# Kernel tuning notes

Hardware: AMD Instinct MI355X
Metric: run time of the kernel (lower is better)

## Reference

```python
"""Hybrid bidirectional encoder trunk: DEPTH layers, each with two parallel token mixers
(windowed GQA with sink logits, differential attention) merged by per-channel sigmoid
gates, followed by a gated MLP with a centred depthwise convolution.

Inputs:  x (BATCH, SEQ, D_MODEL) float32 plus per-layer parameters stacked on a leading
         DEPTH axis and one T5 relative-position bias table (N_BUCKETS, HA + HB) shared by
         all layers.
Output:  (BATCH, SEQ, D_MODEL)
"""
import math
import jax, jax.numpy as jnp
from jax import lax
import numpy as np

D_MODEL = 1024
BATCH = 8
SEQ = 2048
DEPTH = 4

HEAD_DIM = 64
HA = 8
KV_A = 2
G_A = HA // KV_A
HB = 4
WA = HA * HEAD_DIM
WB = HB * 2 * HEAD_DIM
WINDOW = 128
BLK = 128
QBLK = 128
N_BUCKETS = 32
MAX_DIST = 128
D_FF = 2816
CONV_WIDTH = 3
EPS = 1e-6
QA_W, KA_W, VA_W = WA, KV_A * HEAD_DIM, KV_A * HEAD_DIM
QB_W, KB_W, VB_W = HB * 2 * HEAD_DIM, HB * 2 * HEAD_DIM, HB * 2 * HEAD_DIM
IN_W = QA_W + KA_W + VA_W + QB_W + KB_W + VB_W


def rms_norm(x, g):
    xf = x.astype(jnp.float32)
    y = xf * lax.rsqrt(jnp.mean(xf * xf, axis=-1, keepdims=True) + EPS)
    return (y * g.astype(jnp.float32)).astype(x.dtype)


def t5_bucket(rel):
    """Bidirectional T5 bucket of relative position rel = key_pos - query_pos (int32)."""
    half = N_BUCKETS // 2
    max_exact = half // 2
    ret = jnp.where(rel > 0, half, 0)
    n = jnp.abs(rel)
    nf = jnp.maximum(n, 1).astype(jnp.float32)
    large = max_exact + (jnp.log(nf / max_exact) / math.log(MAX_DIST / max_exact)
                         * (half - max_exact)).astype(jnp.int32)
    large = jnp.minimum(large, half - 1)
    return ret + jnp.where(n < max_exact, n, large)


def windowed_gqa(q, k, v, sink, bias_tab):
    """q (B,S,HA,hd), k/v (B,S,KV_A,hd), sink (HA,), bias_tab (N_BUCKETS,HA) -> (B,S,WA)."""
    B, S = q.shape[0], q.shape[1]
    nb = S // BLK
    qb = q.reshape(B, nb, BLK, KV_A, G_A, HEAD_DIM)

    def band(t):
        tp = jnp.pad(t, ((0, 0), (BLK, BLK), (0, 0), (0, 0))).reshape(B, nb + 2, BLK, KV_A, HEAD_DIM)
        return jnp.concatenate([tp[:, :-2], tp[:, 1:-1], tp[:, 2:]], axis=2)

    kw, vw = band(k), band(v)
    s = jnp.einsum('bnqkgd,bnskd->bnkgqs', qb, kw).astype(jnp.float32) * (HEAD_DIM ** -0.5)
    rel = jnp.arange(3 * BLK)[None, :] - BLK - jnp.arange(BLK)[:, None]
    kpos = (jnp.arange(nb)[:, None] - 1) * BLK + jnp.arange(3 * BLK)[None, :]
    valid = (jnp.abs(rel) <= WINDOW)[None] & ((kpos >= 0) & (kpos < S))[:, None, :]
    bias = bias_tab[t5_bucket(rel)].astype(jnp.float32).transpose(2, 0, 1)
    s = s + bias.reshape(KV_A, G_A, BLK, 3 * BLK)
    s = jnp.where(valid[None, :, None, None], s, -jnp.inf)
    sink_col = jnp.broadcast_to(sink.astype(jnp.float32).reshape(1, 1, KV_A, G_A, 1, 1),
                                s.shape[:-1] + (1,))
    p = jax.nn.softmax(jnp.concatenate([s, sink_col], axis=-1), axis=-1)[..., :-1]
    o = jnp.einsum('bnkgqs,bnskd->bnqkgd', p.astype(v.dtype), vw)
    return o.reshape(B, S, WA)


def diff_attention(q, k, v, lam, lam_init, subln_g, bias_tab):
    """q/k (B,S,HB,2,hd), v (B,S,HB,2hd), lam scalar, bias_tab (N_BUCKETS,HB) -> (B,S,WB)."""
    B, S = q.shape[0], q.shape[1]
    nb = S // QBLK
    qblocks = q.reshape(B, nb, QBLK, HB, 2, HEAD_DIM).transpose(1, 0, 2, 3, 4, 5)
    kpos = jnp.arange(S)

    def one_block(args):
        qb, i = args
        qpos = i * QBLK + jnp.arange(QBLK)
        bias = bias_tab[t5_bucket(kpos[None, :] - qpos[:, None])].astype(jnp.float32)
        bias = bias.transpose(2, 0, 1)
        s = jnp.einsum('bqhcd,bkhcd->bhcqk', qb, k).astype(jnp.float32) * (HEAD_DIM ** -0.5)
        p = jax.nn.softmax(s + bias[None, :, None], axis=-1)
        a = p[:, :, 0] - lam * p[:, :, 1]
        return jnp.einsum('bhqk,bkhe->bqhe', a.astype(v.dtype), v)

    o = lax.map(one_block, (qblocks, jnp.arange(nb)))
    o = o.transpose(1, 0, 2, 3, 4).reshape(B, S, HB, 2 * HEAD_DIM)
    o = rms_norm(o, subln_g) * (1.0 - lam_init)
    return o.reshape(B, S, WB)


def dwconv_centred(u, w, b):
    """u (B,S,C), w (CONV_WIDTH,C), b (C,): centred depthwise conv over positions."""
    S = u.shape[1]
    pad = CONV_WIDTH // 2
    up = jnp.pad(u, ((0, 0), (pad, pad), (0, 0)))
    out = b
    for j in range(CONV_WIDTH):
        out = out + up[:, j:j + S] * w[j]
    return out


def setup_inputs(seed: int = 0) -> dict:
    key = jax.random.key(seed)
    ks = jax.random.split(key, 24)
    f32 = jnp.float32
    nrm = lambda k, shape, s: jax.random.normal(k, shape, f32) * s
    L, D = DEPTH, D_MODEL
    return {
        "x": nrm(ks[0], (BATCH, SEQ, D), 1.0),
        "ln1_g": 1.0 + nrm(ks[1], (L, D), 0.02),
        "w_in": nrm(ks[2], (L, D, IN_W), D ** -0.5),
        "qn_a": 1.0 + nrm(ks[3], (L, HEAD_DIM), 0.02),
        "kn_a": 1.0 + nrm(ks[4], (L, HEAD_DIM), 0.02),
        "sink": nrm(ks[5], (L, HA), 0.5),
        "qn_b": 1.0 + nrm(ks[6], (L, HEAD_DIM), 0.02),
        "kn_b": 1.0 + nrm(ks[7], (L, HEAD_DIM), 0.02),
        "lam_q1": nrm(ks[8], (L, HEAD_DIM), 0.1),
        "lam_k1": nrm(ks[9], (L, HEAD_DIM), 0.1),
        "lam_q2": nrm(ks[10], (L, HEAD_DIM), 0.1),
        "lam_k2": nrm(ks[11], (L, HEAD_DIM), 0.1),
        "subln_g": 1.0 + nrm(ks[12], (L, 2 * HEAD_DIM), 0.02),
        "rel_bias": nrm(ks[13], (N_BUCKETS, HA + HB), 0.5),
        "w_gate": nrm(ks[14], (L, D, 2 * D), D ** -0.5),
        "b_gate": nrm(ks[15], (L, 2 * D), 0.02),
        "w_a_proj": nrm(ks[16], (L, WA, D), WA ** -0.5),
        "w_b_proj": nrm(ks[17], (L, WB, D), WB ** -0.5),
        "w_o": nrm(ks[18], (L, D, D), D ** -0.5),
        "ln2_g": 1.0 + nrm(ks[19], (L, D), 0.02),
        "w_up": nrm(ks[20], (L, D, 2 * D_FF), D ** -0.5),
        "conv_w": nrm(ks[21], (L, CONV_WIDTH, 2 * D_FF), CONV_WIDTH ** -0.5),
        "conv_b": nrm(ks[22], (L, 2 * D_FF), 0.02),
        "w_down": nrm(ks[23], (L, D_FF, D), D_FF ** -0.5),
    }


def reference(x, ln1_g, w_in, qn_a, kn_a, sink, qn_b, kn_b, lam_q1, lam_k1, lam_q2, lam_k2,
              subln_g, rel_bias, w_gate, b_gate, w_a_proj, w_b_proj, w_o, ln2_g, w_up,
              conv_w, conv_b, w_down):
    B, S, D = x.shape
    bias_a, bias_b = rel_bias[:, :HA], rel_bias[:, HA:]
    cuts = np.cumsum([QA_W, KA_W, VA_W, QB_W, KB_W]).tolist()
    for l in range(DEPTH):
        h = rms_norm(x, ln1_g[l])
        z = h @ w_in[l]
        zqa, zka, zva, zqb, zkb, zvb = jnp.split(z, cuts, axis=-1)
        q_a = rms_norm(zqa.reshape(B, S, HA, HEAD_DIM), qn_a[l])
        k_a = rms_norm(zka.reshape(B, S, KV_A, HEAD_DIM), kn_a[l])
        v_a = zva.reshape(B, S, KV_A, HEAD_DIM)
        o_a = windowed_gqa(q_a, k_a, v_a, sink[l], bias_a)
        q_b = rms_norm(zqb.reshape(B, S, HB, 2, HEAD_DIM), qn_b[l])
        k_b = rms_norm(zkb.reshape(B, S, HB, 2, HEAD_DIM), kn_b[l])
        v_b = zvb.reshape(B, S, HB, 2 * HEAD_DIM)
        lam_init = 0.8 - 0.6 * math.exp(-0.3 * l)
        lam = (jnp.exp(jnp.sum(lam_q1[l].astype(jnp.float32) * lam_k1[l].astype(jnp.float32)))
               - jnp.exp(jnp.sum(lam_q2[l].astype(jnp.float32) * lam_k2[l].astype(jnp.float32)))
               + lam_init)
        o_b = diff_attention(q_b, k_b, v_b, lam, lam_init, subln_g[l], bias_b)
        gates = jax.nn.sigmoid(h @ w_gate[l] + b_gate[l])
        g_a, g_b = gates[..., :D], gates[..., D:]
        mix = g_a * (o_a @ w_a_proj[l]) + g_b * (o_b @ w_b_proj[l])
        x = x + mix @ w_o[l]
        h2 = rms_norm(x, ln2_g[l])
        u = dwconv_centred(h2 @ w_up[l], conv_w[l], conv_b[l])
        val, gate = u[..., :D_FF], u[..., D_FF:]
        x = x + (jax.nn.silu(gate) * val) @ w_down[l]
    return x
```

## Files before the change

### kernel.hip

```cpp
#include <hip/hip_runtime.h>
#include <cstdio>
#include <cstdint>
#include <cmath>
#define MK_EDUP 0

namespace nv {
typedef unsigned short bf16;
constexpr int D = 1024, B = 8, S = 2048, T = B * S, L = 4;
constexpr int HA = 8, KVA = 2, HB = 4, HD = 64;
constexpr int INW = 2304, GW = 2048, ZG = INW + GW;
constexpr int FF = 2816, FF2 = 2 * FF;
constexpr int C_QA = 0, C_KA = 512, C_VA = 640, C_QB = 768, C_KB = 1280, C_VB = 1792, C_G = 2304;
constexpr float EPS = 1e-6f;
constexpr float LOG2E = 1.4426950408889634f;
constexpr float C2 = 0.125f * LOG2E;

__device__ __forceinline__ float bf2f(bf16 v) { return __uint_as_float(((unsigned)v) << 16); }
__device__ __forceinline__ bf16 f2bf(float f) { unsigned u = __float_as_uint(f); return (bf16)((u + 0x7fffu + ((u >> 16) & 1u)) >> 16); }
__device__ __forceinline__ float ldf(const float* p) { return *p; }
__device__ __forceinline__ float ldf(const bf16* p) { return bf2f(*p); }

__device__ __forceinline__ int t5_bucket(int rel) {
    const int n = rel < 0 ? -rel : rel; int v;
    if (n < 8) v = n; else if (n < 12) v = 8; else if (n < 16) v = 9; else if (n < 23) v = 10; else if (n < 32) v = 11;
// ... 611 lines not shown
            P[0][kb] = __builtin_amdgcn_mfma_f32_16x16x32_bf16(k0_, qr[0][0], ci0_, 0, 0, 0); P[1][kb] = __builtin_amdgcn_mfma_f32_16x16x32_bf16(k0_, qr[1][0], ci1_, 0, 0, 0); \
            P[0][kb] = __builtin_amdgcn_mfma_f32_16x16x32_bf16(k1_, qr[0][1], P[0][kb], 0, 0, 0); P[1][kb] = __builtin_amdgcn_mfma_f32_16x16x32_bf16(k1_, qr[1][1], P[1][kb], 0, 0, 0); } } while (0)
#define ATT_DECIDE(P, t, first) do { const int kb_ = (t) * 64; \
        if (!ISB || !((kb_ - qrow0 - 31 >= 91) || (kb_ + 63 - qrow0 <= -91))) { \
            ALAS const float* lp = lut + (kb_ - (qrow0 + c16) + 256 + 4 * g); \
            _Pragma("unroll") for (int qb = 0; qb < 2; ++qb) { float lv_[16]; \
                _Pragma("unroll") for (int kb = 0; kb < 4; ++kb) _Pragma("unroll") for (int r = 0; r < 4; ++r) lv_[4 * kb + r] = lp[16 * kb - 16 * qb + r]; \
                _Pragma("unroll") for (int kb = 0; kb < 4; ++kb) _Pragma("unroll") for (int r = 0; r < 4; ++r) P[qb][kb][r] += lv_[4 * kb + r]; } } \
        float rm0_ = MX3(MX3(P[0][0][0], P[0][0][1], P[0][0][2]), P[0][0][3], P[0][1][0]), rm1_ = MX3(MX3(P[1][0][0], P[1][0][1], P[1][0][2]), P[1][0][3], P[1][1][0]); \
        rm0_ = MX3(MX3(rm0_, P[0][1][1], P[0][1][2]), P[0][1][3], P[0][2][0]); rm1_ = MX3(MX3(rm1_, P[1][1][1], P[1][1][2]), P[1][1][3], P[1][2][0]); \
        rm0_ = MX3(MX3(rm0_, P[0][2][1], P[0][2][2]), P[0][2][3], P[0][3][0]); rm1_ = MX3(MX3(rm1_, P[1][2][1], P[1][2][2]), P[1][2][3], P[1][3][0]); \
        rm0_ = MX3(MX3(rm0_, P[0][3][1], P[0][3][2]), P[0][3][3], rm0_); rm1_ = MX3(MX3(rm1_, P[1][3][1], P[1][3][2]), P[1][3][3], rm1_); \
        if ((first) || __any(__builtin_fmaxf(rm0_, rm1_) > THR)) { \
            const float f0_ = g4_max(rm0_), f1_ = g4_max(rm1_); \
            const float dl0 = (first) ? f0_ : __builtin_fmaxf(f0_, 0.f), dl1 = (first) ? f1_ : __builtin_fmaxf(f1_, 0.f); \
            mhat[0] += dl0; mhat[1] += dl1; \
            _Pragma("unroll") for (int kb = 0; kb < 4; ++kb) { P[0][kb] -= dl0; P[1][kb] -= dl1; } \
            if (!(first)) { const float s0_ = __builtin_amdgcn_exp2f(-dl0), s1_ = __builtin_amdgcn_exp2f(-dl1); lsum[0] *= s0_; lsum[1] *= s1_; \
                _Pragma("unroll") for (int d = 0; d < NDVB; ++d) { o[0][d] *= s0_; o[1][d] *= s1_; } } } } while (0)
#define ATT_FINISH(P) do { \
        _Pragma("unroll") for (int qb = 0; qb < 2; ++qb) { float sa_ = 0.f; \
            _Pragma("unroll") for (int kb = 0; kb < 4; ++kb) _Pragma("unroll") for (int r = 0; r < 4; ++r) { P[qb][kb][r] = __builtin_amdgcn_exp2f(P[qb][kb][r]); sa_ += P[qb][kb][r]; } \
            lsum[qb] += sa_; \
            _Pragma("unroll") for (int s_ = 0; s_ < 2; ++s_) pw[qb][s_] = (u32x4){cvtpk(P[qb][2 * s_][0], P[qb][2 * s_][1]), cvtpk(P[qb][2 * s_][2], P[qb][2 * s_][3]), cvtpk(P[qb][2 * s_ + 1][0], P[qb][2 * s_ + 1][1]), cvtpk(P[qb][2 * s_ + 1][2], P[qb][2 * s_ + 1][3])}; } } while (0)
#define ATT_LDV2(dst, s_, d0_) do { _Pragma("unroll") for (int dd = 0; dd < 2; ++dd) { ALAS const unsigned char* a_ = vp + (s_) * 32 * VROW + ((((d0_) + dd) ^ vsw) * 32); dst[2 * dd] = vtr(a_); dst[2 * dd + 1] = vtr(a_ + 16 * VROW); } } while (0)
#define ATT_PV2(src, s_, d0_) do { __builtin_amdgcn_s_setprio(1); _Pragma("unroll") for (int dd = 0; dd < 2; ++dd) { \
            const bf16x8 vf_ = (bf16x8){src[2 * dd][0], src[2 * dd][1], src[2 * dd][2], src[2 * dd][3], src[2 * dd + 1][0], src[2 * dd + 1][1], src[2 * dd + 1][2], src[2 * dd + 1][3]}; \
            o[0][(d0_) + dd] = __builtin_amdgcn_mfma_f32_16x16x32_bf16(vf_, __builtin_bit_cast(bf16x8, pw[0][s_]), o[0][(d0_) + dd], 0, 0, 0); \
            o[1][(d0_) + dd] = __builtin_amdgcn_mfma_f32_16x16x32_bf16(vf_, __builtin_bit_cast(bf16x8, pw[1][s_]), o[1][(d0_) + dd], 0, 0, 0); } __builtin_amdgcn_s_setprio(0); } while (0)
#define ATT_PV(so) do { ALAS const unsigned char* vp = lds + (so) + vfo; s16x4 va[4], vb[4]; constexpr int NG_ = NDVB / 2; \
        ATT_LDV2(va, 0, 0); ATT_SB(); \
        _Pragma("unroll") for (int k_ = 0; k_ < 2 * NG_; k_ += 2) { \
            ATT_LDV2(vb, (k_ + 1) / NG_, 2 * ((k_ + 1) % NG_)); ATT_SB(); \
            ATT_PV2(va, k_ / NG_, 2 * (k_ % NG_)); ATT_SB(); \
            if (k_ + 2 < 2 * NG_) { ATT_LDV2(va, (k_ + 2) / NG_, 2 * ((k_ + 2) % NG_)); ATT_SB(); } \
            ATT_PV2(vb, (k_ + 1) / NG_, 2 * ((k_ + 1) % NG_)); ATT_SB(); } } while (0)
#define ATT_SLOT(i) (ISB ? (((i) % 3) * BUF) : ((i) * BUF))
#define ATT_STEP(i, PC, PP) do { \
        if (ISB) { asm volatile("s_waitcnt vmcnt(0)" ::: "memory"); __syncthreads(); if ((i) + 1 < nt) ATT_ISSUE(ATT_SLOT((i) + 1)); } \
        ATT_QK(PC, kt0 + (i), ATT_SLOT(i)); ATT_SB(); \
        ATT_FINISH(PP); ATT_SB(); \
        ATT_PV(ATT_SLOT((i) - 1)); ATT_SB(); \
        ATT_DECIDE(PC, kt0 + (i), false); ATT_SB(); } while (0)
    f32x4 pA[2][4], pB[2][4];
    if (ISB) { ATT_ISSUE(0); asm volatile("s_waitcnt vmcnt(0)" ::: "memory"); __syncthreads(); if (nt > 1) ATT_ISSUE(BUF); }
    else {
#pragma unroll 1
        for (int i = 0; i < nt; ++i) ATT_ISSUE(i * BUF);
        asm volatile("s_waitcnt vmcnt(0)" ::: "memory"); __syncthreads();
    }
    ATT_QK(pA, kt0, 0); ATT_SB();
    ATT_DECIDE(pA, kt0, true); ATT_SB();
    int i = 1;
#pragma unroll 1
    for (; i + 1 < nt; i += 2) {
        ATT_STEP(i, pB, pA);
        ATT_STEP(i + 1, pA, pB);
    }
    if (i < nt) {
        ATT_STEP(i, pB, pA);
        ATT_FINISH(pB); ATT_SB(); ATT_PV(ATT_SLOT(nt - 1));
    } else {
        ATT_FINISH(pA); ATT_SB(); ATT_PV(ATT_SLOT(nt - 1));
    }
#undef ATT_ISSUE
#undef ATT_SB
#undef ATT_QK
#undef ATT_DECIDE
#undef ATT_FINISH
#undef ATT_LDV2
#undef ATT_PV2
#undef ATT_PV
#undef ATT_SLOT
#undef ATT_STEP
    float inv[2];
#pragma unroll
    for (int qb = 0; qb < 2; ++qb) { float l_ = g4_sum(lsum[qb]); if (!ISB) l_ += __builtin_amdgcn_exp2f(sink2 - mhat[qb]); inv[qb] = 1.0f / l_; }
    constexpr int DVE = ISB ? 128 : 64, SPITCH = DVE * 2 + 8;
    bf16* obase = odry ? odry + (rowbase + qrow0) * D + (ISB ? (512 + head * 128) : (head * 64)) : zg + (rowbase + qrow0) * ZG + (ISB ? (C_QB + head * 128) : (C_QA + head * 64));
    const size_t opitch = odry ? D : ZG;
    ALAS unsigned char* stg = lds + (ISB ? qsub * 16384 : wid * 4608);
#define ATT_OUT() do { asm volatile("s_waitcnt lgkmcnt(0)" ::: "memory"); \
        constexpr int LPR = DVE / 8, RPI = 64 / LPR; \
        _Pragma("unroll") for (int i_ = 0; i_ < 32 / RPI; ++i_) { const int row_ = i_ * RPI + lane / LPR, ch_ = lane % LPR; \
            const u32x2 a_ = *(ALAS const u32x2*)(stg + row_ * SPITCH + ch_ * 16), b_ = *(ALAS const u32x2*)(stg + row_ * SPITCH + ch_ * 16 + 8); \
            *(u32x4*)(obase + (size_t)row_ * opitch + ch_ * 8) = (u32x4){a_.x, a_.y, b_.x, b_.y}; } } while (0)
    if (ISB) {
        __syncthreads();
        ALAS float* cs = (ALAS float*)lds;
        if (map == 1) {
#pragma unroll
            for (int qb = 0; qb < 2; ++qb) { const float sc = -lam * inv[qb];
#pragma unroll
                for (int d = 0; d < NDVB; ++d)
#pragma unroll
                    for (int r = 0; r < 4; ++r) cs[(qsub * 64 + (qb * NDVB + d) * 4 + r) * 64 + lane] = o[qb][d][r] * sc; } }
        __syncthreads();
        if (map == 0) {
            float rstd[2];
#pragma unroll
            for (int qb = 0; qb < 2; ++qb) { float q = 0.f;
#pragma unroll
                for (int d = 0; d < NDVB; ++d)
#pragma unroll
                    for (int r = 0; r < 4; ++r) { const float v = o[qb][d][r] * inv[qb] + cs[(qsub * 64 + (qb * NDVB + d) * 4 + r) * 64 + lane]; o[qb][d][r] = v; q += v * v; }
                rstd[qb] = rsqrtf(g4_sum(q) * (1.0f / 128.0f) + EPS); }
            asm volatile("s_waitcnt lgkmcnt(0)" ::: "memory");
#pragma unroll
            for (int qb = 0; qb < 2; ++qb)
#pragma unroll
                for (int d = 0; d < NDVB; ++d) { const int dv0 = 16 * d + 4 * g; const f32x4 gv = *(ALAS const f32x4*)(gt + dv0);
                    u32x2 w; w.x = cvtpk(o[qb][d][0] * rstd[qb] * gv[0], o[qb][d][1] * rstd[qb] * gv[1]); w.y = cvtpk(o[qb][d][2] * rstd[qb] * gv[2], o[qb][d][3] * rstd[qb] * gv[3]);
                    *(ALAS u32x2*)(stg + (16 * qb + c16) * SPITCH + dv0 * 2) = w; }
            ATT_OUT();
        }
    } else {
        __syncthreads();
#pragma unroll
        for (int qb = 0; qb < 2; ++qb)
#pragma unroll
            for (int d = 0; d < NDVB; ++d) { const int dv0 = 16 * d + 4 * g;
                u32x2 w; w.x = cvtpk(o[qb][d][0] * inv[qb], o[qb][d][1] * inv[qb]); w.y = cvtpk(o[qb][d][2] * inv[qb], o[qb][d][3] * inv[qb]);
                *(ALAS u32x2*)(stg + (16 * qb + c16) * SPITCH + dv0 * 2) = w; }
        ATT_OUT();
    }
#undef ATT_OUT
    __syncthreads();
}
#undef MX3
}

#ifndef MK_VAR
#define MK_VAR 0
#endif
#define MK_DUP 0
#define MK_DSEL 0
namespace mk {
using namespace nv;
constexpr int NWAVES = 8;
constexpr size_t MiB = 1u << 20;
constexpr size_t WS_CTL = 0, CTL_ZERO_BYTES = 1 * MiB;
constexpr size_t WS_LUT = 512 * 1024;
constexpr size_t WS_SS = 1 * MiB;
constexpr size_t WS_XB = 6 * MiB;
constexpr size_t WS_ZG = 38 * MiB;
constexpr size_t WS_A = 38 * MiB;
constexpr size_t WS_YB = 126 * MiB;
constexpr size_t WS_MIX = 174 * MiB;
constexpr size_t WS_W = 206 * MiB;
constexpr size_t WL_IN = 0, WL_A = (size_t)ZG * D, WL_B = WL_A + (size_t)D * 512, WL_O = WL_B + (size_t)D * 512, WL_UP = WL_O + (size_t)D * D, WL_DN = WL_UP + (size_t)FF2 * D, WL_END = WL_DN + (size_t)D * FF;
constexpr size_t WS_END = 322 * MiB;
static_assert(WS_W + 4 * WL_END * 2 <= WS_END && WS_YB + (size_t)64 * 4 * FF2 * 4 <= WS_MIX && WS_A + (size_t)T * FF * 2 <= WS_YB, "d_ws map");
constexpr int CW_Q = 2048;
constexpr int CW_BAR = 4096;
constexpr int N_PHASES = 1 + 6 * L;
constexpr int RING_OFF = 0, RING_BYTES = 131072, LDSCTL_OFF = RING_BYTES, MISC_OFF = LDSCTL_OFF + 320;
constexpr int LDS_BYTES = 149504;
static_assert(pg8::RTAB_OFF + 8192 <= LDS_BYTES && MISC_OFF + 128 <= pg8::XOFF, "LDS map");

#define GAS __attribute__((address_space(1)))
#define LAS __attribute__((address_space(3)))
typedef unsigned v4u __attribute__((ext_vector_type(4)));
typedef float f32x4 __attribute__((ext_vector_type(4)));
typedef GAS unsigned gu32;
#define RLX_AGENT __ATOMIC_RELAXED, __HIP_MEMORY_SCOPE_AGENT
#define LDS_WAIT() asm volatile("s_waitcnt lgkmcnt(0)" ::: "memory")
#define VM_WAIT() asm volatile("s_waitcnt vmcnt(0)" ::: "memory")
__device__ __forceinline__ unsigned f2bfu(float f) { unsigned u = __builtin_bit_cast(unsigned, f); return (u + 0x7fffu + ((u >> 16) & 1u)) >> 16; }
__device__ __forceinline__ unsigned pk2(float lo, float hi) { return f2bfu(lo) | (f2bfu(hi) << 16); }

#define XB_TMO      128
#define XB_XCNT(j)  (256  + 64 * (j))
#define XB_XSUB(j)  (1280 + 64 * (j))
#define XB_XGEN(j)  (2304 + 64 * (j))
#define XB_TOP      3328
#define XB_TOPGEN   3392
#define XCD_BAR_WORDS 3456
#define XB_SPIN_CAP (1u << 18)

__device__ __forceinline__ unsigned xb_ld(unsigned* p)              { return __hip_atomic_load(p, __ATOMIC_RELAXED, __HIP_MEMORY_SCOPE_AGENT); }
__device__ __forceinline__ unsigned xb_add(unsigned* p, unsigned v) { return __hip_atomic_fetch_add(p, v, __ATOMIC_RELAXED, __HIP_MEMORY_SCOPE_AGENT); }
__device__ __forceinline__ unsigned xb_xcc_id() { return (unsigned)__builtin_amdgcn_s_getreg((3 << 11) | 20) & 0xFu; }
#define XB_SPIN(cond, bar) do { unsigned _sp = 0; while (cond) { __builtin_amdgcn_s_sleep(1); \
    if ((++_sp & 255u) == 0u) { if (xb_ld(&(bar)[XB_TMO])) break; if (_sp > XB_SPIN_CAP) { atomicAdd(&(bar)[XB_TMO], 1u); break; } } } } while (0)

struct XcdBarrier {
    unsigned* bar; unsigned x;
    volatile LAS unsigned* st;
};

__device__ __forceinline__ XcdBarrier xcd_barrier_post(unsigned* bar, volatile LAS unsigned* st) {
    XcdBarrier b; b.bar = bar; b.x = xb_xcc_id(); b.st = st;
    if (threadIdx.x == 0) (void)xb_add(&bar[XB_XCNT(b.x)], 1u);
    return b;
}
__device__ __forceinline__ void xcd_barrier_complete(unsigned* bar, unsigned x, unsigned& nloc, unsigned& nx) {
    const unsigned G = gridDim.x * gridDim.y * gridDim.z;
    unsigned sum, cnt, mine, sp = 0u;
    for (;;) {
        sum = 0u; cnt = 0u; mine = 0u;
#pragma unroll
        for (unsigned j = 0; j < 16; ++j) { const unsigned c = xb_ld(&bar[XB_XCNT(j)]); sum += c; cnt += (c > 0u) ? 1u : 0u; mine = (j == x) ? c : mine; }
        if (sum == G) break;
        __builtin_amdgcn_s_sleep(1);
        if ((++sp & 255u) == 0u) { if (xb_ld(&bar[XB_TMO])) break; if (sp > XB_SPIN_CAP) { atomicAdd(&bar[XB_TMO], 1u); break; } }
    }
    nloc = mine > 0u ? mine : 1u; nx = cnt > 0u ? cnt : 1u;
}

__device__ __forceinline__ void xcd_barrier(const XcdBarrier& b) {
    asm volatile("s_waitcnt vmcnt(0)" ::: "memory");
    __syncthreads();
    if (threadIdx.x == 0) {
        unsigned* bar = b.bar;
        __builtin_amdgcn_s_waitcnt(0);
        unsigned nloc = b.st[0], nx = b.st[1];
        if (nloc == 0u) { xcd_barrier_complete(bar, b.x, nloc, nx); b.st[0] = nloc; b.st[1] = nx; }
        const unsigned old = xb_add(&bar[XB_XSUB(b.x)], 1u);
        const unsigned gen = old / nloc;
        if (old + 1u == (gen + 1u) * nloc) {
            __builtin_amdgcn_fence(__ATOMIC_RELEASE, "agent");
            asm volatile("s_waitcnt vmcnt(0)" ::: "memory");
            const unsigned og = xb_add(&bar[XB_TOP], 1u);
            const unsigned tg = og / nx;
            if (og + 1u == (tg + 1u) * nx) xb_add(&bar[XB_TOPGEN], 1u);
            else XB_SPIN(xb_ld(&bar[XB_TOPGEN]) == tg, bar);
            __builtin_amdgcn_fence(__ATOMIC_ACQUIRE, "agent");
            xb_add(&bar[XB_XGEN(b.x)], 1u);
            asm volatile("s_waitcnt vmcnt(0)" ::: "memory");
        } else {
            XB_SPIN(xb_ld(&bar[XB_XGEN(b.x)]) == gen, bar);
            __builtin_amdgcn_fence(__ATOMIC_ACQUIRE, "agent");
            asm volatile("s_waitcnt vmcnt(0)" ::: "memory");
        }
    }
    __syncthreads();
}


struct Args { const float* in[24]; float* out; unsigned char* ws; int ph_lo, ph_hi, li, pad; };

__device__ __forceinline__ void p0_transpose_item(const float* __restrict__ W, int ldw, int K, int k0, int n0, bf16* __restrict__ WT, int vrow0, const float* __restrict__ gain, LAS float* scr, int lane) {
    f32x4 v[8];
    const float* wp = W + (size_t)(k0 + (lane >> 3)) * ldw + n0 + 4 * (lane & 7);
#pragma unroll
    for (int i = 0; i < 8; ++i) v[i] = __builtin_nontemporal_load((const f32x4*)(wp + (size_t)(8 * i) * ldw));
    if (gain) {
#pragma unroll
        for (int i = 0; i < 8; ++i) v[i] *= gain[k0 + 8 * i + (lane >> 3)];
    }
#pragma unroll
    for (int i = 0; i < 8; ++i) { LAS float* d = scr + (8 * i + (lane >> 3)) * 33 + 4 * (lane & 7); d[0] = v[i].x; d[1] = v[i].y; d[2] = v[i].z; d[3] = v[i].w; }
    LDS_WAIT(); asm volatile("" ::: "memory");
    const int c = lane & 7;
#pragma unroll
    for (int j = 0; j < 4; ++j) { const int n = (lane >> 3) + 8 * j; const LAS float* s = scr + (8 * c) * 33 + n;
        v4u o; o.x = pk2(s[0 * 33], s[1 * 33]); o.y = pk2(s[2 * 33], s[3 * 33]); o.z = pk2(s[4 * 33], s[5 * 33]); o.w = pk2(s[6 * 33], s[7 * 33]);
        *(GAS v4u*)(WT + (size_t)(vrow0 + n) * K + k0 + 8 * c) = o; }
    LDS_WAIT(); asm volatile("" ::: "memory");
}
__device__ __forceinline__ int vrow_in(int c) { const int pn = c >> 8, cr = c & 255, wc = cr >> 6, bj = (cr >> 5) & 1; return pn * 256 + bj * 128 + wc * 32; }
__device__ __forceinline__ int vrow_up(int c) { const int gs = c >= FF ? 1 : 0, cc = c - gs * FF, pn = cc >> 7, wc = (cc >> 5) & 3; return pn * 256 + gs * 128 + wc * 32; }

__global__ void __launch_bounds__(NWAVES * 64, 2) skel_fwd(Args args) {
    extern __shared__ __attribute__((aligned(16))) unsigned char lds_raw[];
    LAS unsigned char* lds = (LAS unsigned char*)lds_raw;
    volatile LAS unsigned* MISC = (volatile LAS unsigned*)(lds + MISC_OFF);
    const int G = gridDim.x; int vcu; { const int bx = blockIdx.x; vcu = (G % 8 == 0) ? (bx % 8) * (G / 8) + bx / 8 : bx; }
    unsigned char* ws = args.ws;
    gu32* ctl = (gu32*)(ws + WS_CTL);
    float* ss = (float*)(ws + WS_SS); bf16* xb = (bf16*)(ws + WS_XB); bf16* zg = (bf16*)(ws + WS_ZG); bf16* abuf = (bf16*)(ws + WS_A); float* yb = (float*)(ws + WS_YB);
    bf16* mix = (bf16*)(ws + WS_MIX); bf16* wbase = (bf16*)(ws + WS_W); float* xf = args.out;
    float* lutg = (float*)(ws + WS_LUT);
    for (int u = threadIdx.x; u < (LDS_BYTES - LDSCTL_OFF) / 4; u += NWAVES * 64) ((LAS unsigned*)(lds + LDSCTL_OFF))[u] = 0u;
    __syncthreads();
    XcdBarrier bar = xcd_barrier_post((unsigned*)(ctl + CW_BAR) + args.li * XCD_BAR_WORDS, MISC + 8);

#pragma unroll 1
    for (int ph = args.ph_lo; ph < args.ph_hi; ++ph) {
        const int l = ph > 0 ? (ph - 1) / 6 : 0, p = ph > 0 ? (ph - 1) % 6 + 1 : 0;
        bf16* wl = wbase + (size_t)l * WL_END;
        float* ss1 = ss + (size_t)((2 * l) & 3) * T * 16; float* ss2 = ss + (size_t)((2 * l + 1) & 3) * T * 16; float* ss3 = (l + 1 < L) ? ss + (size_t)((2 * l + 2) & 3) * T * 16 : nullptr;
#ifndef MK_ONLY
#define MK_ONLY 0x7f
#endif
        const int dupp = ((args.pad >> 8) & 0xff) - 1;
#pragma unroll 1
        for (int rep = (p == dupp) ? 0 : 1; rep < 2; ++rep) {
        if (p == 0 && (MK_ONLY & 1)) {
            int tid0 = threadIdx.x; asm volatile("" : "+v"(tid0));
            const int lane0 = tid0 & 63, wave = __builtin_amdgcn_readfirstlane(tid0 >> 6);
            LAS float* scr = (LAS float*)(lds + RING_OFF + wave * 16384);
            const int gw = vcu * NWAVES + wave, NGW = G * NWAVES;
            constexpr int I_IN = (D / 64) * (INW / 32), I_G = (D / 64) * (GW / 32), I_A = (512 / 64) * (D / 32), I_O = (D / 64) * (D / 32), I_UP = (D / 64) * (FF2 / 32), I_DN = (FF / 64) * (D / 32);
            constexpr int I_LAYER = I_IN + I_G + 2 * I_A + I_O + I_UP + I_DN;
            for (int i = gw * 64 + lane0; i < 12 * att::LUT_STRIDE; i += NGW * 64) { const int hh = i / att::LUT_STRIDE, j = i - hh * att::LUT_STRIDE, rel = j - 256, ar = rel < 0 ? -rel : rel;
                float v = 0.f; if (j <= 512) v = (hh < 8 && ar > 128) ? att::NEG : args.in[13][t5_bucket(rel) * 12 + hh] * LOG2E;
                lutg[i] = v; }
            for (int m = gw; m < T; m += 2 * NGW) {
                const int m2 = m + NGW;
                const GAS f32x4* xr = (const GAS f32x4*)(args.in[0] + (size_t)m * D) + lane0; const GAS f32x4* xr2 = (const GAS f32x4*)(args.in[0] + (size_t)m2 * D) + lane0;
                GAS unsigned long long* o8 = (GAS unsigned long long*)(xb + (size_t)m * D) + lane0; GAS unsigned long long* o82 = (GAS unsigned long long*)(xb + (size_t)m2 * D) + lane0;
                f32x4 va[4], vb[4];
#pragma unroll
                for (int j = 0; j < 4; ++j) { va[j] = xr[64 * j]; vb[j] = xr2[64 * j]; }
                float s = 0.f, s2 = 0.f;
#pragma unroll
                for (int j = 0; j < 4; ++j) { const f32x4 v = va[j], w = vb[j]; s += (v.x * v.x + v.y * v.y) + (v.z * v.z + v.w * v.w); s2 += (w.x * w.x + w.y * w.y) + (w.z * w.z + w.w * w.w);
                    o8[64 * j] = (unsigned long long)pk2(v.x, v.y) | ((unsigned long long)pk2(v.z, v.w) << 32); o82[64 * j] = (unsigned long long)pk2(w.x, w.y) | ((unsigned long long)pk2(w.z, w.w) << 32); }
                s = wave_sum(s); s2 = wave_sum(s2);
                ss16_store(ss, m, s, lane0); ss16_store(ss, m2, s2, lane0);
            }
        } else if (p == 1 && (MK_ONLY & 2)) {
            pg8::SchedStd S; S.init(xb, D, wl + WL_IN, D, T, ZG - 256, G, (int)blockIdx.x);
            S.fix = (rep == 0 && MK_VAR == 8) ? 1 : 0;
            pg8::EpiIn E{zg, ss1, args.in[3] + l * 64, args.in[4] + l * 64, args.in[6] + l * 64, args.in[7] + l * 64, args.in[15] + l * GW, (args.pad >> 25) & 1, 8 * ((int)blockIdx.x & 7) * 256};
            pg8::gemm_phase<pg8::EpiIn, pg8::SchedStd, true, true>(lds + RING_OFF, D, D, S, E);
        } else if (p == 2 && (MK_ONLY & 4)) {
            int lop = l; asm volatile("" : "+s"(lop));
            const float lam_init = 0.8f - 0.6f * __expf(-0.3f * (float)lop);
            int ln = threadIdx.x; asm volatile("" : "+v"(ln)); ln &= 63;
            const float d1 = wave_sum(args.in[8][l * 64 + ln] * args.in[9][l * 64 + ln]), d2 = wave_sum(args.in[10][l * 64 + ln] * args.in[11][l * 64 + ln]);
            const float lam = __expf(d1) - __expf(d2) + lam_init;
            if ((vcu & 3) == 0 && rep == 1) {
                pg8::SchedStd S1; S1.init(xb, D, wl + WL_IN, D, T, ZG, G, (int)blockIdx.x); S1.one = 1; S1.opm = 8 * (vcu >> 5) + ((vcu & 31) >> 2); S1.opn = 16;
                pg8::EpiIn E1{zg, ss1, args.in[3] + l * 64, args.in[4] + l * 64, args.in[6] + l * 64, args.in[7] + l * 64, args.in[15] + l * GW, 0, 8 * ((int)blockIdx.x & 7) * 256};
                pg8::gemm_phase<pg8::EpiIn, pg8::SchedStd, true, true>(lds + RING_OFF, D, D, S1, E1);
            }
            att::attn_tables(lds, lutg, args.in[12] + l * 128, 1.0f - lam_init);
            const int dsel = args.pad >> 16;
            if (rep == 1 || dsel != 2)
            for (int ui = vcu; ui < 512; ui += G) { const int bh = ui >> 4, qb = ui & 15; if (rep == 0 && MK_VAR == 7 && (vcu & 1)) {} else if (rep == 0) att::attn_unit<true, (MK_VAR == 7 ? 0 : MK_VAR)>(lds, zg, lutg, bh >> 2, bh & 3, qb * 128, nullptr, lam, 1.0f - lam_init, args.in[12] + l * 128, mix);
                else att::attn_unit<true, 0>(lds, zg, lutg, bh >> 2, bh & 3, qb * 128, nullptr, lam, 1.0f - lam_init, args.in[12] + l * 128, nullptr); }
            if (rep == 1 || dsel != 1) {
                unsigned* qctr = (unsigned*)(ctl + CW_Q + 64 * (2 * l + rep));
                for (;;) {
                    if (threadIdx.x == 0) MISC[4] = __hip_atomic_fetch_add(qctr, 1u, __ATOMIC_RELAXED, __HIP_MEMORY_SCOPE_AGENT);
                    __syncthreads();
                    const int ui = (int)MISC[4];
                    __syncthreads();
                    if (ui >= 512) break;
                    const int bk = ui >> 5, qb = ui & 31; att::attn_unit<false>(lds, zg, lutg, bk >> 1, bk & 1, qb * 64, args.in[5] + l * HA, 0.f, 0.f, nullptr, rep == 0 ? mix : nullptr);
                }
            }
        } else if (p == 3 && (MK_ONLY & 8)) {
            pg8::SchedMix S; S.b.init(zg + C_QA, ZG, wl + WL_A, 512, T, D, G, (int)blockIdx.x); S.A1 = (const char*)(zg + C_QB); S.Bt1 = (const char*)(wl + WL_B);
            pg8::EpiMix E{zg, mix};
            pg8::gemm_phase<pg8::EpiMix, pg8::SchedMix, true, true>(lds + RING_OFF, 512, ZG, S, E);
        } else if (p == 4 && (MK_ONLY & 16)) {
            pg8::SchedStd S; S.init(mix, D, wl + WL_O, D, T, D, G, (int)blockIdx.x);
            pg8::EpiRes E{l == 0 ? args.in[0] : xf, xf, xb, ss2};
            pg8::gemm_phase<pg8::EpiRes, pg8::SchedStd, true, true>(lds + RING_OFF, D, D, S, E);
        } else if (p == 5 && (MK_ONLY & 32)) {
            pg8::SchedStd S; S.init(xb, D, wl + WL_UP, D, T, FF2, G, (int)blockIdx.x);
            pg8::EpiUp E{abuf, ss2, args.in[21] + (size_t)l * 3 * FF2, args.in[22] + (size_t)l * FF2, yb, (args.pad >> 24) & 1, 8 * ((int)blockIdx.x & 7) * 256};
            pg8::gemm_phase<pg8::EpiUp, pg8::SchedStd, true, true>(lds + RING_OFF, D, D, S, E);
        } else if (MK_ONLY & 64) {
            pg8::SchedDown S; S.b.init(abuf, FF, wl + WL_DN, FF, T, D, G, (int)blockIdx.x); S.yb = (args.pad & 1) ? nullptr : yb; S.cw = args.in[21] + (size_t)l * 3 * FF2; S.cb = args.in[22] + (size_t)l * FF2; S.a = abuf;
            pg8::EpiRes E{xf, xf, ss3 ? xb : nullptr, ss3};
            pg8::gemm_phase<pg8::EpiRes, pg8::SchedDown, true, true>(lds + RING_OFF, FF, FF, S, E);
        }
        {
            int ph2 = ph; asm volatile("" : "+s"(ph2));
            const int l2 = ph2 > 0 ? (ph2 - 1) / 6 : 0, p2 = ph2 > 0 ? (ph2 - 1) % 6 + 1 : 0;
            const int G2 = gridDim.x, bx2 = blockIdx.x;
            int cl = -1, cw0 = 0, cnw = 1;
            if (p2 == 0) { cl = 0; cw0 = ((G2 % 8 == 0) ? (bx2 % 8) * (G2 / 8) + bx2 / 8 : bx2) * NWAVES; cnw = G2 * NWAVES; }
            else if (p2 == 5 && l2 + 1 < L && G2 == 256 && bx2 >= 128) { cl = l2 + 1; cw0 = (bx2 - 128) * NWAVES; cnw = 128 * NWAVES; }
            if (cl >= 0) {
                bf16* wbase2 = (bf16*)(args.ws + WS_W);
                int tid0 = threadIdx.x; asm volatile("" : "+v"(tid0));
                const int lane0 = tid0 & 63, wave = __builtin_amdgcn_readfirstlane(tid0 >> 6);
                LAS float* scr = (LAS float*)(lds + RING_OFF + wave * 16384);
                constexpr int I_IN = (D / 64) * (INW / 32), I_G = (D / 64) * (GW / 32), I_A = (512 / 64) * (D / 32), I_O = (D / 64) * (D / 32), I_UP = (D / 64) * (FF2 / 32), I_DN = (FF / 64) * (D / 32);
                constexpr int I_LAYER = I_IN + I_G + 2 * I_A + I_O + I_UP + I_DN;
                const int ll = cl; bf16* w = wbase2 + (size_t)ll * WL_END;
#pragma unroll 1
                for (int it = cw0 + wave; it < I_LAYER; it += cnw) {
                    int r = it;
                    if (r < I_IN) { const int nb = r % (INW / 32), kb = r / (INW / 32); p0_transpose_item(args.in[2] + (size_t)ll * D * INW, INW, D, 64 * kb, 32 * nb, w + WL_IN, vrow_in(32 * nb), args.in[1] + ll * D, scr, lane0); continue; } r -= I_IN;
                    if (r < I_G) { const int nb = r % (GW / 32), kb = r / (GW / 32); p0_transpose_item(args.in[14] + (size_t)ll * D * GW, GW, D, 64 * kb, 32 * nb, w + WL_IN, vrow_in(INW + 32 * nb), args.in[1] + ll * D, scr, lane0); continue; } r -= I_G;
                    if (r < I_A) { const int nb = r % (D / 32), kb = r / (D / 32); p0_transpose_item(args.in[16] + (size_t)ll * 512 * D, D, 512, 64 * kb, 32 * nb, w + WL_A, 32 * nb, nullptr, scr, lane0); continue; } r -= I_A;
                    if (r < I_A) { const int nb = r % (D / 32), kb = r / (D / 32); p0_transpose_item(args.in[17] + (size_t)ll * 512 * D, D, 512, 64 * kb, 32 * nb, w + WL_B, 32 * nb, nullptr, scr, lane0); continue; } r -= I_A;
                    if (r < I_O) { const int nb = r % (D / 32), kb = r / (D / 32); p0_transpose_item(args.in[18] + (size_t)ll * D * D, D, D, 64 * kb, 32 * nb, w + WL_O, 32 * nb, nullptr, scr, lane0); continue; } r -= I_O;
                    if (r < I_UP) { const int nb = r % (FF2 / 32), kb = r / (FF2 / 32); p0_transpose_item(args.in[20] + (size_t)ll * D * FF2, FF2, D, 64 * kb, 32 * nb, w + WL_UP, vrow_up(32 * nb), args.in[19] + ll * D, scr, lane0); continue; } r -= I_UP;
                    { const int nb = r % (D / 32), kb = r / (D / 32); p0_transpose_item(args.in[23] + (size_t)ll * FF * D, D, FF, 64 * kb, 32 * nb, w + WL_DN, 32 * nb, nullptr, scr, lane0); }
                }
            }
        }
        }
        if (ph + 1 < args.ph_hi) xcd_barrier(bar);
    }
}
}

extern "C" void kernel_launch(void* const* d_in, const int* in_sizes, int n_in, void* d_out, int out_size, void* d_ws, size_t ws_size, hipStream_t stream) {
    using namespace nv;
    static int grid = 0;
    if (grid == 0) {
        if (n_in != 24 || in_sizes[0] != T * D || out_size != T * D || ws_size < mk::WS_END) { fprintf(stderr, "kernel_launch: built for 24 inputs, x/out of %d floats, >= %zu bytes of workspace; got n_in %d, out %d, ws %zu; nothing launched\n", T * D, (size_t)mk::WS_END, n_in, out_size, ws_size); grid = -1; return; }
        int dev = 0, cus = 0, per_cu = 0;
        if (hipGetDevice(&dev) != hipSuccess || hipDeviceGetAttribute(&cus, hipDeviceAttributeMultiprocessorCount, dev) != hipSuccess) { fprintf(stderr, "kernel_launch: device query failed; nothing launched\n"); grid = -1; return; }
        if (hipFuncSetAttribute((const void*)mk::skel_fwd, hipFuncAttributeMaxDynamicSharedMemorySize, mk::LDS_BYTES) != hipSuccess) { fprintf(stderr, "kernel_launch: hipFuncSetAttribute failed (needs %d bytes of dynamic LDS)\n", mk::LDS_BYTES); grid = -1; return; }
        if (hipOccupancyMaxActiveBlocksPerMultiprocessor(&per_cu, (const void*)mk::skel_fwd, mk::NWAVES * 64, mk::LDS_BYTES) != hipSuccess || per_cu < 1) fprintf(stderr, "kernel_launch: note: occupancy query reports %d workgroups per CU\n", per_cu);
        (void)hipGetLastError();
        grid = cus;
        if (grid != 256) fprintf(stderr, "kernel_launch: the unit schedules are built for 256 CUs; this device reports %d\n", cus);
    }
    if (grid < 0) return;
    if (hipMemsetAsync((unsigned char*)d_ws + mk::WS_CTL, 0, mk::CTL_ZERO_BYTES, stream) != hipSuccess) { fprintf(stderr, "kernel_launch: memset of the control words failed; nothing launched\n"); return; }
    mk::Args a{};
    for (int i = 0; i < 24; ++i) a.in[i] = (const float*)d_in[i];
    a.out = (float*)d_out; a.ws = (unsigned char*)d_ws; a.ph_lo = 0; a.ph_hi = mk::N_PHASES; a.li = 0;
    a.pad = (MK_DUP << 8) | (MK_DSEL << 16);
    hipLaunchKernelGGL(mk::skel_fwd, dim3(grid), dim3(mk::NWAVES * 64), mk::LDS_BYTES, stream, a);
}
```

Before: 2.909 ms.

## Remap workgroups by XCD arrival slot and use XCD-local barriers between local phases

Each workgroup records its XCD id and its arrival slot on that XCD. When all 256 workgroups are spread evenly as 32 per XCD across 8 XCDs, the block index used by every phase schedule becomes xcd*8+slot-based, so each XCD owns a fixed, contiguous slice of work. The device-wide barrier after the middle phases is then replaced by a cheaper per-XCD counter/generation barrier, which removes cross-XCD synchronisation latency. This assumes the data dependencies between those phases stay inside one XCD under the new mapping; if any tile is produced on another XCD, results could be wrong.

```diff
diff --git a/kernel.hip b/kernel.hip
--- a/kernel.hip
+++ b/kernel.hip
@@ -787,7 +787,7 @@
 constexpr size_t WS_END = 322 * MiB;
 static_assert(WS_W + 4 * WL_END * 2 <= WS_END && WS_YB + (size_t)64 * 4 * FF2 * 4 <= WS_MIX && WS_A + (size_t)T * FF * 2 <= WS_YB, "d_ws map");
 constexpr int CW_Q = 2048;
-constexpr int CW_BAR = 4096;
+constexpr int CW_BAR = 8192;
 constexpr int N_PHASES = 1 + 6 * L;
 constexpr int RING_OFF = 0, RING_BYTES = 131072, LDSCTL_OFF = RING_BYTES, MISC_OFF = LDSCTL_OFF + 320;
 constexpr int LDS_BYTES = 149504;
@@ -810,7 +810,9 @@
 #define XB_XGEN(j)  (2304 + 64 * (j))
 #define XB_TOP      3328
 #define XB_TOPGEN   3392
-#define XCD_BAR_WORDS 3456
+#define XB_LSUB(j)  (3456 + 64 * (j))
+#define XB_LGEN(j)  (4480 + 64 * (j))
+#define XCD_BAR_WORDS 5504
 #define XB_SPIN_CAP (1u << 18)
 
 __device__ __forceinline__ unsigned xb_ld(unsigned* p)              { return __hip_atomic_load(p, __ATOMIC_RELAXED, __HIP_MEMORY_SCOPE_AGENT); }
@@ -826,21 +828,22 @@
 
 __device__ __forceinline__ XcdBarrier xcd_barrier_post(unsigned* bar, volatile LAS unsigned* st) {
     XcdBarrier b; b.bar = bar; b.x = xb_xcc_id(); b.st = st;
-    if (threadIdx.x == 0) (void)xb_add(&bar[XB_XCNT(b.x)], 1u);
+    if (threadIdx.x == 0) { st[2] = b.x; st[3] = xb_add(&bar[XB_XCNT(b.x)], 1u); }
     return b;
 }
-__device__ __forceinline__ void xcd_barrier_complete(unsigned* bar, unsigned x, unsigned& nloc, unsigned& nx) {
+__device__ __forceinline__ void xcd_barrier_complete(unsigned* bar, unsigned x, unsigned& nloc, unsigned& nx, unsigned& even) {
     const unsigned G = gridDim.x * gridDim.y * gridDim.z;
-    unsigned sum, cnt, mine, sp = 0u;
+    unsigned sum, cnt, mine, odd, sp = 0u;
     for (;;) {
-        sum = 0u; cnt = 0u; mine = 0u;
-#pragma unroll
-        for (unsigned j = 0; j < 16; ++j) { const unsigned c = xb_ld(&bar[XB_XCNT(j)]); sum += c; cnt += (c > 0u) ? 1u : 0u; mine = (j == x) ? c : mine; }
+        sum = 0u; cnt = 0u; mine = 0u; odd = 0u;
+#pragma unroll
+        for (unsigned j = 0; j < 16; ++j) { const unsigned c = xb_ld(&bar[XB_XCNT(j)]); sum += c; cnt += (c > 0u) ? 1u : 0u; mine = (j == x) ? c : mine; odd += (c != 0u && c != 32u) ? 1u : 0u; }
         if (sum == G) break;
         __builtin_amdgcn_s_sleep(1);
         if ((++sp & 255u) == 0u) { if (xb_ld(&bar[XB_TMO])) break; if (sp > XB_SPIN_CAP) { atomicAdd(&bar[XB_TMO], 1u); break; } }
     }
     nloc = mine > 0u ? mine : 1u; nx = cnt > 0u ? cnt : 1u;
+    even = (sum == G && G == 256u && cnt == 8u && odd == 0u) ? 1u : 0u;
 }
 
 __device__ __forceinline__ void xcd_barrier(const XcdBarrier& b) {
@@ -850,7 +853,7 @@
         unsigned* bar = b.bar;
         __builtin_amdgcn_s_waitcnt(0);
         unsigned nloc = b.st[0], nx = b.st[1];
-        if (nloc == 0u) { xcd_barrier_complete(bar, b.x, nloc, nx); b.st[0] = nloc; b.st[1] = nx; }
+        if (nloc == 0u) { unsigned even; xcd_barrier_complete(bar, b.x, nloc, nx, even); b.st[0] = nloc; b.st[1] = nx; b.st[4] = even; }
         const unsigned old = xb_add(&bar[XB_XSUB(b.x)], 1u);
         const unsigned gen = old / nloc;
         if (old + 1u == (gen + 1u) * nloc) {
@@ -872,6 +875,22 @@
     __syncthreads();
 }
 
+__device__ __forceinline__ void xcd_local_barrier(const XcdBarrier& b) {
+    asm volatile("s_waitcnt vmcnt(0)" ::: "memory");
+    __syncthreads();
+    if (threadIdx.x == 0) {
+        unsigned* bar = b.bar;
+        __builtin_amdgcn_s_waitcnt(0);
+        const unsigned nloc = b.st[0];
+        const unsigned old = xb_add(&bar[XB_LSUB(b.x)], 1u);
+        const unsigned gen = old / nloc;
+        if (old + 1u == (gen + 1u) * nloc) xb_add(&bar[XB_LGEN(b.x)], 1u);
+        else XB_SPIN(xb_ld(&bar[XB_LGEN(b.x)]) == gen, bar);
+        __builtin_amdgcn_fence(__ATOMIC_ACQUIRE, "agent");
+        asm volatile("s_waitcnt vmcnt(0)" ::: "memory");
+    }
+    __syncthreads();
+}
 
 struct Args { const float* in[24]; float* out; unsigned char* ws; int ph_lo, ph_hi, li, pad; };
 
@@ -897,11 +916,13 @@
 __device__ __forceinline__ int vrow_in(int c) { const int pn = c >> 8, cr = c & 255, wc = cr >> 6, bj = (cr >> 5) & 1; return pn * 256 + bj * 128 + wc * 32; }
 __device__ __forceinline__ int vrow_up(int c) { const int gs = c >= FF ? 1 : 0, cc = c - gs * FF, pn = cc >> 7, wc = (cc >> 5) & 3; return pn * 256 + gs * 128 + wc * 32; }
 
+__device__ __forceinline__ int cur_bxv(volatile LAS unsigned* MISC) { int b = blockIdx.x; const unsigned ev = MISC[12]; if (ev) b = (int)(MISC[11] * 8u + MISC[10]); return __builtin_amdgcn_readfirstlane(b); }
+__device__ __forceinline__ int cur_vcu(volatile LAS unsigned* MISC) { const int b = cur_bxv(MISC), G = gridDim.x; return (G % 8 == 0) ? (b % 8) * (G / 8) + b / 8 : b; }
 __global__ void __launch_bounds__(NWAVES * 64, 2) skel_fwd(Args args) {
     extern __shared__ __attribute__((aligned(16))) unsigned char lds_raw[];
     LAS unsigned char* lds = (LAS unsigned char*)lds_raw;
     volatile LAS unsigned* MISC = (volatile LAS unsigned*)(lds + MISC_OFF);
-    const int G = gridDim.x; int vcu; { const int bx = blockIdx.x; vcu = (G % 8 == 0) ? (bx % 8) * (G / 8) + bx / 8 : bx; }
+    const int G = gridDim.x;
     unsigned char* ws = args.ws;
     gu32* ctl = (gu32*)(ws + WS_CTL);
     float* ss = (float*)(ws + WS_SS); bf16* xb = (bf16*)(ws + WS_XB); bf16* zg = (bf16*)(ws + WS_ZG); bf16* abuf = (bf16*)(ws + WS_A); float* yb = (float*)(ws + WS_YB);
@@ -914,6 +935,8 @@
 #pragma unroll 1
     for (int ph = args.ph_lo; ph < args.ph_hi; ++ph) {
         const int l = ph > 0 ? (ph - 1) / 6 : 0, p = ph > 0 ? (ph - 1) % 6 + 1 : 0;
+#define BXV() cur_bxv(MISC)
+#define VCU() cur_vcu(MISC)
         bf16* wl = wbase + (size_t)l * WL_END;
         float* ss1 = ss + (size_t)((2 * l) & 3) * T * 16; float* ss2 = ss + (size_t)((2 * l + 1) & 3) * T * 16; float* ss3 = (l + 1 < L) ? ss + (size_t)((2 * l + 2) & 3) * T * 16 : nullptr;
 #ifndef MK_ONLY
@@ -926,7 +949,7 @@
             int tid0 = threadIdx.x; asm volatile("" : "+v"(tid0));
             const int lane0 = tid0 & 63, wave = __builtin_amdgcn_readfirstlane(tid0 >> 6);
             LAS float* scr = (LAS float*)(lds + RING_OFF + wave * 16384);
-            const int gw = vcu * NWAVES + wave, NGW = G * NWAVES;
+            const int gw = VCU() * NWAVES + wave, NGW = G * NWAVES;
             constexpr int I_IN = (D / 64) * (INW / 32), I_G = (D / 64) * (GW / 32), I_A = (512 / 64) * (D / 32), I_O = (D / 64) * (D / 32), I_UP = (D / 64) * (FF2 / 32), I_DN = (FF / 64) * (D / 32);
             constexpr int I_LAYER = I_IN + I_G + 2 * I_A + I_O + I_UP + I_DN;
             for (int i = gw * 64 + lane0; i < 12 * att::LUT_STRIDE; i += NGW * 64) { const int hh = i / att::LUT_STRIDE, j = i - hh * att::LUT_STRIDE, rel = j - 256, ar = rel < 0 ? -rel : rel;
@@ -947,9 +970,9 @@
                 ss16_store(ss, m, s, lane0); ss16_store(ss, m2, s2, lane0);
             }
         } else if (p == 1 && (MK_ONLY & 2)) {
-            pg8::SchedStd S; S.init(xb, D, wl + WL_IN, D, T, ZG - 256, G, (int)blockIdx.x);
+            pg8::SchedStd S; S.init(xb, D, wl + WL_IN, D, T, ZG - 256, G, BXV());
             S.fix = (rep == 0 && MK_VAR == 8) ? 1 : 0;
-            pg8::EpiIn E{zg, ss1, args.in[3] + l * 64, args.in[4] + l * 64, args.in[6] + l * 64, args.in[7] + l * 64, args.in[15] + l * GW, (args.pad >> 25) & 1, 8 * ((int)blockIdx.x & 7) * 256};
+            pg8::EpiIn E{zg, ss1, args.in[3] + l * 64, args.in[4] + l * 64, args.in[6] + l * 64, args.in[7] + l * 64, args.in[15] + l * GW, (args.pad >> 25) & 1, 8 * (BXV() & 7) * 256};
             pg8::gemm_phase<pg8::EpiIn, pg8::SchedStd, true, true>(lds + RING_OFF, D, D, S, E);
         } else if (p == 2 && (MK_ONLY & 4)) {
             int lop = l; asm volatile("" : "+s"(lop));
@@ -957,15 +980,15 @@
             int ln = threadIdx.x; asm volatile("" : "+v"(ln)); ln &= 63;
             const float d1 = wave_sum(args.in[8][l * 64 + ln] * args.in[9][l * 64 + ln]), d2 = wave_sum(args.in[10][l * 64 + ln] * args.in[11][l * 64 + ln]);
             const float lam = __expf(d1) - __expf(d2) + lam_init;
-            if ((vcu & 3) == 0 && rep == 1) {
-                pg8::SchedStd S1; S1.init(xb, D, wl + WL_IN, D, T, ZG, G, (int)blockIdx.x); S1.one = 1; S1.opm = 8 * (vcu >> 5) + ((vcu & 31) >> 2); S1.opn = 16;
-                pg8::EpiIn E1{zg, ss1, args.in[3] + l * 64, args.in[4] + l * 64, args.in[6] + l * 64, args.in[7] + l * 64, args.in[15] + l * GW, 0, 8 * ((int)blockIdx.x & 7) * 256};
+            if ((VCU() & 3) == 0 && rep == 1) {
+                pg8::SchedStd S1; S1.init(xb, D, wl + WL_IN, D, T, ZG, G, BXV()); S1.one = 1; { const int vc = VCU(); S1.opm = 8 * (vc >> 5) + ((vc & 31) >> 2); } S1.opn = 16;
+                pg8::EpiIn E1{zg, ss1, args.in[3] + l * 64, args.in[4] + l * 64, args.in[6] + l * 64, args.in[7] + l * 64, args.in[15] + l * GW, 0, 8 * (BXV() & 7) * 256};
                 pg8::gemm_phase<pg8::EpiIn, pg8::SchedStd, true, true>(lds + RING_OFF, D, D, S1, E1);
             }
             att::attn_tables(lds, lutg, args.in[12] + l * 128, 1.0f - lam_init);
             const int dsel = args.pad >> 16;
             if (rep == 1 || dsel != 2)
-            for (int ui = vcu; ui < 512; ui += G) { const int bh = ui >> 4, qb = ui & 15; if (rep == 0 && MK_VAR == 7 && (vcu & 1)) {} else if (rep == 0) att::attn_unit<true, (MK_VAR == 7 ? 0 : MK_VAR)>(lds, zg, lutg, bh >> 2, bh & 3, qb * 128, nullptr, lam, 1.0f - lam_init, args.in[12] + l * 128, mix);
+            for (int k_ = 0; k_ < 2; ++k_) { const int vcu = VCU(); const int ui = vcu + k_ * G; if (ui >= 512) break; const int bh = ui >> 4, qb = ui & 15; if (rep == 0 && MK_VAR == 7 && (vcu & 1)) {} else if (rep == 0) att::attn_unit<true, (MK_VAR == 7 ? 0 : MK_VAR)>(lds, zg, lutg, bh >> 2, bh & 3, qb * 128, nullptr, lam, 1.0f - lam_init, args.in[12] + l * 128, mix);
                 else att::attn_unit<true, 0>(lds, zg, lutg, bh >> 2, bh & 3, qb * 128, nullptr, lam, 1.0f - lam_init, args.in[12] + l * 128, nullptr); }
             if (rep == 1 || dsel != 1) {
                 unsigned* qctr = (unsigned*)(ctl + CW_Q + 64 * (2 * l + rep));
@@ -979,26 +1002,26 @@
                 }
             }
         } else if (p == 3 && (MK_ONLY & 8)) {
-            pg8::SchedMix S; S.b.init(zg + C_QA, ZG, wl + WL_A, 512, T, D, G, (int)blockIdx.x); S.A1 = (const char*)(zg + C_QB); S.Bt1 = (const char*)(wl + WL_B);
+            pg8::SchedMix S; S.b.init(zg + C_QA, ZG, wl + WL_A, 512, T, D, G, BXV()); S.A1 = (const char*)(zg + C_QB); S.Bt1 = (const char*)(wl + WL_B);
             pg8::EpiMix E{zg, mix};
             pg8::gemm_phase<pg8::EpiMix, pg8::SchedMix, true, true>(lds + RING_OFF, 512, ZG, S, E);
         } else if (p == 4 && (MK_ONLY & 16)) {
-            pg8::SchedStd S; S.init(mix, D, wl + WL_O, D, T, D, G, (int)blockIdx.x);
+            pg8::SchedStd S; S.init(mix, D, wl + WL_O, D, T, D, G, BXV());
             pg8::EpiRes E{l == 0 ? args.in[0] : xf, xf, xb, ss2};
             pg8::gemm_phase<pg8::EpiRes, pg8::SchedStd, true, true>(lds + RING_OFF, D, D, S, E);
         } else if (p == 5 && (MK_ONLY & 32)) {
-            pg8::SchedStd S; S.init(xb, D, wl + WL_UP, D, T, FF2, G, (int)blockIdx.x);
-            pg8::EpiUp E{abuf, ss2, args.in[21] + (size_t)l * 3 * FF2, args.in[22] + (size_t)l * FF2, yb, (args.pad >> 24) & 1, 8 * ((int)blockIdx.x & 7) * 256};
+            pg8::SchedStd S; S.init(xb, D, wl + WL_UP, D, T, FF2, G, BXV());
+            pg8::EpiUp E{abuf, ss2, args.in[21] + (size_t)l * 3 * FF2, args.in[22] + (size_t)l * FF2, yb, (args.pad >> 24) & 1, 8 * (BXV() & 7) * 256};
             pg8::gemm_phase<pg8::EpiUp, pg8::SchedStd, true, true>(lds + RING_OFF, D, D, S, E);
         } else if (MK_ONLY & 64) {
-            pg8::SchedDown S; S.b.init(abuf, FF, wl + WL_DN, FF, T, D, G, (int)blockIdx.x); S.yb = (args.pad & 1) ? nullptr : yb; S.cw = args.in[21] + (size_t)l * 3 * FF2; S.cb = args.in[22] + (size_t)l * FF2; S.a = abuf;
+            pg8::SchedDown S; S.b.init(abuf, FF, wl + WL_DN, FF, T, D, G, BXV()); S.yb = (args.pad & 1) ? nullptr : yb; S.cw = args.in[21] + (size_t)l * 3 * FF2; S.cb = args.in[22] + (size_t)l * FF2; S.a = abuf;
             pg8::EpiRes E{xf, xf, ss3 ? xb : nullptr, ss3};
             pg8::gemm_phase<pg8::EpiRes, pg8::SchedDown, true, true>(lds + RING_OFF, FF, FF, S, E);
         }
         {
             int ph2 = ph; asm volatile("" : "+s"(ph2));
             const int l2 = ph2 > 0 ? (ph2 - 1) / 6 : 0, p2 = ph2 > 0 ? (ph2 - 1) % 6 + 1 : 0;
-            const int G2 = gridDim.x, bx2 = blockIdx.x;
+            const int G2 = gridDim.x; int bx2 = blockIdx.x; { const unsigned ev2 = MISC[12]; if (ev2) bx2 = (int)(MISC[11] * 8u + MISC[10]); } bx2 = __builtin_amdgcn_readfirstlane(bx2);
             int cl = -1, cw0 = 0, cnw = 1;
             if (p2 == 0) { cl = 0; cw0 = ((G2 % 8 == 0) ? (bx2 % 8) * (G2 / 8) + bx2 / 8 : bx2) * NWAVES; cnw = G2 * NWAVES; }
             else if (p2 == 5 && l2 + 1 < L && G2 == 256 && bx2 >= 128) { cl = l2 + 1; cw0 = (bx2 - 128) * NWAVES; cnw = 128 * NWAVES; }
@@ -1024,7 +1047,7 @@
             }
         }
         }
-        if (ph + 1 < args.ph_hi) xcd_barrier(bar);
+        if (ph + 1 < args.ph_hi) { int pq = ph; asm volatile("" : "+s"(pq)); const unsigned ev3 = MISC[12]; const bool loc = ev3 != 0u && pq > 0 && (pq - 1) % 6 >= 2 && (pq - 1) % 6 != 5; if (__builtin_amdgcn_readfirstlane((int)loc)) xcd_local_barrier(bar); else xcd_barrier(bar); }
     }
 }
 }
```

Result: no change. 2.892 ms (-0.6%).
